# Optimization experiments

Hardware: AMD Instinct MI355X
Metric: run time of the kernel (lower is better)

Reference implementation:

```python
import math
import jax, jax.numpy as jnp
from jax import lax

D_MODEL = 1024
BATCH = 8
SEQ = 2048
DEPTH = 1
DEC_BATCH = 128
DEC_SEQ = 1

D_MIX = D_MODEL
C_CONV = D_MIX // 2
CONV_WIDTH = 31
DN_HEADS = 4
DN_DK = (D_MIX - C_CONV) // DN_HEADS
DN_DV = DN_DK
DN_QK = DN_HEADS * DN_DK
DN_V = DN_HEADS * DN_DV
QKV_COLS = 2 * DN_QK + DN_V
SHORT_CONV = 4
DN_CHUNK = 64
N_MEM = 256
MEM_HEADS = 4
MEM_HD = D_MODEL // MEM_HEADS
D_FF = -(-8 * D_MODEL // (3 * 256)) * 256

O_GLU_A = 0
O_GLU_B = C_CONV
O_QKV = 2 * C_CONV
O_Z = O_QKV + QKV_COLS
O_BETA = O_Z + DN_V
O_DECAY = O_BETA + DN_HEADS
IN_COLS = O_DECAY + DN_HEADS


def rms_norm(x, g, eps=1e-6):
    xf = x.astype(jnp.float32)
    y = xf * lax.rsqrt(jnp.mean(xf * xf, axis=-1, keepdims=True) + eps)
    return (y * g.astype(jnp.float32)).astype(x.dtype)


def layer_norm(x, g, b, eps=1e-5):
    xf = x.astype(jnp.float32)
    mu = jnp.mean(xf, axis=-1, keepdims=True)
    xc = xf - mu
    y = xc * lax.rsqrt(jnp.mean(xc * xc, axis=-1, keepdims=True) + eps)
    return (y * g.astype(jnp.float32) + b.astype(jnp.float32)).astype(x.dtype)


def l2_norm(x, eps=1e-6):
    return x * lax.rsqrt(jnp.sum(x * x, axis=-1, keepdims=True) + eps)


def causal_depthwise_conv(x, buf, w):
    xp = jnp.concatenate([buf.astype(x.dtype), x], axis=1)
    y = lax.conv_general_dilated(xp, w[:, None, :].astype(x.dtype), window_strides=(1,), padding='VALID',
                                 dimension_numbers=('NWC', 'WIO', 'NWC'), feature_group_count=x.shape[-1])
    return y, xp[:, xp.shape[1] - (w.shape[0] - 1):]


def gated_delta_chunked(q, k, v, g, beta, s0):
    bsz, seq = q.shape[0], q.shape[1]
    c = min(DN_CHUNK, seq)
    n = -(-seq // c)
    pad = n * c - seq
    if pad:
        padw = lambda t: jnp.pad(t, [(0, 0), (0, pad)] + [(0, 0)] * (t.ndim - 2))
        q, k, v, g, beta = padw(q), padw(k), padw(v), padw(g), padw(beta)

    def chunks(t):
        t = t.reshape((bsz, n, c) + t.shape[2:])
        return jnp.swapaxes(jnp.swapaxes(t, 0, 1), 2, 3)

    q, k, v, g, beta = chunks(q), chunks(k), chunks(v), chunks(g), chunks(beta)
    gc = jnp.cumsum(g, axis=-1)
    incl = jnp.tril(jnp.ones((c, c), dtype=bool))
    strict = jnp.tril(jnp.ones((c, c), dtype=bool), k=-1)
    decay = jnp.exp(jnp.where(incl, gc[..., :, None] - gc[..., None, :], -jnp.inf))
    kb = k * beta[..., None]
    lower = jnp.where(strict, jnp.einsum('nbhid,nbhjd->nbhij', kb, k) * decay, 0.0)
    a_mat = lower + jnp.eye(c, dtype=lower.dtype)
    u = lax.linalg.triangular_solve(a_mat, v * beta[..., None], left_side=True, lower=True, unit_diagonal=True)
    w = lax.linalg.triangular_solve(a_mat, kb * jnp.exp(gc)[..., None], left_side=True, lower=True,
                                    unit_diagonal=True)
    qk = jnp.where(incl, jnp.einsum('nbhid,nbhjd->nbhij', q, k) * decay, 0.0)

    def step(s, xs):
        q_i, k_i, u_i, w_i, g_i, qk_i = xs
        v_new = u_i - jnp.einsum('bhcd,bhde->bhce', w_i, s)
        o_i = (jnp.einsum('bhcd,bhde->bhce', q_i * jnp.exp(g_i)[..., None], s)
               + jnp.einsum('bhij,bhje->bhie', qk_i, v_new))
        g_last = g_i[..., -1]
        k_dec = k_i * jnp.exp(g_last[..., None] - g_i)[..., None]
        s = s * jnp.exp(g_last)[..., None, None] + jnp.einsum('bhcd,bhce->bhde', k_dec, v_new)
        return s, o_i

    s_fin, o = lax.scan(step, s0, (q, k, u, w, gc, qk))
    o = jnp.swapaxes(jnp.swapaxes(o, 2, 3), 0, 1).reshape(bsz, n * c, o.shape[2], o.shape[-1])[:, :seq]
    return o, s_fin


def parallel_mixer(h, conv_buf, sc_buf, s0, w_in, conv_w, conv_b, conv_ln_g, conv_ln_b, sc_w, a_log, dt_bias,
                   dn_norm, w_out):
    bsz, seq, _ = h.shape
    p = h @ w_in
    u = p[..., O_GLU_A:O_GLU_B] * jax.nn.sigmoid(p[..., O_GLU_B:O_QKV])
    c, new_conv_buf = causal_depthwise_conv(u, conv_buf, conv_w)
    c = jax.nn.silu(layer_norm(c + conv_b, conv_ln_g, conv_ln_b))
    qkv, new_sc_buf = causal_depthwise_conv(p[..., O_QKV:O_Z], sc_buf, sc_w)
    qkv = jax.nn.silu(qkv).astype(jnp.float32)
    q = l2_norm(qkv[..., :DN_QK].reshape(bsz, seq, DN_HEADS, DN_DK)) * (DN_DK ** -0.5)
    k = l2_norm(qkv[..., DN_QK:2 * DN_QK].reshape(bsz, seq, DN_HEADS, DN_DK))
    v = qkv[..., 2 * DN_QK:].reshape(bsz, seq, DN_HEADS, DN_DV)
    beta = jax.nn.sigmoid(p[..., O_BETA:O_DECAY].astype(jnp.float32))
    g = -jnp.exp(a_log.astype(jnp.float32)) * jax.nn.softplus(
        p[..., O_DECAY:IN_COLS].astype(jnp.float32) + dt_bias.astype(jnp.float32))
    o, s_new = gated_delta_chunked(q, k, v, g, beta, s0.astype(jnp.float32))
    z = p[..., O_Z:O_BETA].reshape(bsz, seq, DN_HEADS, DN_DV).astype(jnp.float32)
    o = rms_norm(o, dn_norm) * jax.nn.silu(z)
    d = o.reshape(bsz, seq, DN_V).astype(h.dtype)
    y = jnp.concatenate([c, d], axis=-1) @ w_out
    return y, new_conv_buf, new_sc_buf, s_new.astype(h.dtype)


def memory_kv(mem, norm_mem_kv, w_mk, w_mv):
    bsz, n_mem, _ = mem.shape
    m = rms_norm(mem, norm_mem_kv)
    k = (m @ w_mk).reshape(bsz, n_mem, MEM_HEADS, MEM_HD)
    v = (m @ w_mv).reshape(bsz, n_mem, MEM_HEADS, MEM_HD)
    return k, v


def memory_attend(h, mem_k, mem_v, w_mq, w_mo):
    bsz, seq, _ = h.shape
    q = (h @ w_mq).reshape(bsz, seq, MEM_HEADS, MEM_HD)
    s = jnp.einsum('blhd,bmhd->bhlm', q.astype(jnp.float32), mem_k.astype(jnp.float32)) * (MEM_HD ** -0.5)
    pr = jax.nn.softmax(s, axis=-1)
    o = jnp.einsum('bhlm,bmhd->blhd', pr, mem_v.astype(jnp.float32)).astype(h.dtype)
    return o.reshape(bsz, seq, MEM_HEADS * MEM_HD) @ w_mo


def swiglu(h, w_gate, w_up, w_down):
    return (jax.nn.silu(h @ w_gate) * (h @ w_up)) @ w_down


def decoder_layer(x, conv_buf, sc_buf, s0, mem_k, mem_v, norm_mix, w_in, conv_w, conv_b, conv_ln_g, conv_ln_b,
                  sc_w, a_log, dt_bias, dn_norm, w_out, norm_mem_q, w_mq, w_mo, norm_ffn, w_gate, w_up, w_down):
    y, conv_buf, sc_buf, s = parallel_mixer(rms_norm(x, norm_mix), conv_buf, sc_buf, s0, w_in, conv_w, conv_b,
                                            conv_ln_g, conv_ln_b, sc_w, a_log, dt_bias, dn_norm, w_out)
    x = x + y
    x = x + memory_attend(rms_norm(x, norm_mem_q), mem_k, mem_v, w_mq, w_mo)
    x = x + swiglu(rms_norm(x, norm_ffn), w_gate, w_up, w_down)
    return x, conv_buf, sc_buf, s


def setup_inputs(seed: int = 0) -> dict:
    key = jax.random.key(seed)
    ks = jax.random.split(key, 32)

    def nrm(k, shape, scale):
        return jax.random.normal(k, shape, jnp.float32) * scale

    def gain(k, shape):
        return 1.0 + 0.05 * jax.random.normal(k, shape, jnp.float32)

    dt = jnp.exp(jax.random.uniform(ks[10], (DEPTH, DN_HEADS), jnp.float32, math.log(1e-3), math.log(1e-1)))
    return {
        'x_prompt': nrm(ks[0], (BATCH, SEQ, D_MODEL), 1.0),
        'x_sample': nrm(ks[1], (DEC_BATCH, DEC_SEQ, D_MODEL), 1.0),
        'mem_prompt': nrm(ks[2], (BATCH, N_MEM, D_MODEL), 1.0),
        'cache_conv': nrm(ks[3], (DEPTH, DEC_BATCH, CONV_WIDTH - 1, C_CONV), 0.5),
        'state_short_conv': nrm(ks[4], (DEPTH, DEC_BATCH, SHORT_CONV - 1, QKV_COLS), 1.0),
        'state_delta': nrm(ks[5], (DEPTH, DEC_BATCH, DN_HEADS, DN_DK, DN_DV), 0.1),
        'cache_mem_k': nrm(ks[6], (DEPTH, DEC_BATCH, N_MEM, MEM_HEADS, MEM_HD), 1.0),
        'cache_mem_v': nrm(ks[7], (DEPTH, DEC_BATCH, N_MEM, MEM_HEADS, MEM_HD), 1.0),
        'norm_mix': gain(ks[8], (DEPTH, D_MODEL)),
        'w_in': nrm(ks[9], (DEPTH, D_MODEL, IN_COLS), D_MODEL ** -0.5),
        'conv_w': nrm(ks[11], (DEPTH, CONV_WIDTH, C_CONV), CONV_WIDTH ** -0.5),
        'conv_b': nrm(ks[12], (DEPTH, C_CONV), 0.02),
        'conv_ln_g': gain(ks[13], (DEPTH, C_CONV)),
        'conv_ln_b': nrm(ks[14], (DEPTH, C_CONV), 0.02),
        'sc_w': nrm(ks[15], (DEPTH, SHORT_CONV, QKV_COLS), SHORT_CONV ** -0.5),
        'a_log': jnp.log(jax.random.uniform(ks[16], (DEPTH, DN_HEADS), jnp.float32, 1.0, 16.0)),
        'dt_bias': dt + jnp.log(-jnp.expm1(-dt)),
        'dn_norm': gain(ks[17], (DEPTH, DN_DV)),
        'w_out': nrm(ks[18], (DEPTH, D_MIX, D_MODEL), D_MIX ** -0.5),
        'norm_mem_q': gain(ks[19], (DEPTH, D_MODEL)),
        'norm_mem_kv': gain(ks[20], (DEPTH, D_MODEL)),
        'w_mq': nrm(ks[21], (DEPTH, D_MODEL, MEM_HEADS * MEM_HD), D_MODEL ** -0.5),
        'w_mk': nrm(ks[22], (DEPTH, D_MODEL, MEM_HEADS * MEM_HD), D_MODEL ** -0.5),
        'w_mv': nrm(ks[23], (DEPTH, D_MODEL, MEM_HEADS * MEM_HD), D_MODEL ** -0.5),
        'w_mo': nrm(ks[24], (DEPTH, MEM_HEADS * MEM_HD, D_MODEL), (MEM_HEADS * MEM_HD) ** -0.5),
        'norm_ffn': gain(ks[25], (DEPTH, D_MODEL)),
        'w_gate': nrm(ks[26], (DEPTH, D_MODEL, D_FF), D_MODEL ** -0.5),
        'w_up': nrm(ks[27], (DEPTH, D_MODEL, D_FF), D_MODEL ** -0.5),
        'w_down': nrm(ks[28], (DEPTH, D_FF, D_MODEL), D_FF ** -0.5),
        'norm_f': gain(ks[29], (D_MODEL,)),
    }


def reference(x_prompt, x_sample, mem_prompt, cache_conv, state_short_conv, state_delta, cache_mem_k, cache_mem_v,
              norm_mix, w_in, conv_w, conv_b, conv_ln_g, conv_ln_b, sc_w, a_log, dt_bias, dn_norm, w_out,
              norm_mem_q, norm_mem_kv, w_mq, w_mk, w_mv, w_mo, norm_ffn, w_gate, w_up, w_down, norm_f):
    bp = x_prompt.shape[0]
    dt_ = x_prompt.dtype
    xp, xs = x_prompt, x_sample
    conv_p, sc_p, dl_p, mk_p, mv_p = [], [], [], [], []
    conv_s, sc_s, dl_s = [], [], []
    for l in range(DEPTH):
        lw = (norm_mix[l], w_in[l], conv_w[l], conv_b[l], conv_ln_g[l], conv_ln_b[l], sc_w[l], a_log[l],
              dt_bias[l], dn_norm[l], w_out[l], norm_mem_q[l], w_mq[l], w_mo[l], norm_ffn[l], w_gate[l],
              w_up[l], w_down[l])
        mk, mv = memory_kv(mem_prompt, norm_mem_kv[l], w_mk[l], w_mv[l])
        xp, cb, sb, st = decoder_layer(
            xp, jnp.zeros((bp, CONV_WIDTH - 1, C_CONV), dt_), jnp.zeros((bp, SHORT_CONV - 1, QKV_COLS), dt_),
            jnp.zeros((bp, DN_HEADS, DN_DK, DN_DV), dt_), mk, mv, *lw)
        conv_p.append(cb); sc_p.append(sb); dl_p.append(st); mk_p.append(mk); mv_p.append(mv)
        xs, cb, sb, st = decoder_layer(xs, cache_conv[l], state_short_conv[l], state_delta[l], cache_mem_k[l],
                                       cache_mem_v[l], *lw)
        conv_s.append(cb); sc_s.append(sb); dl_s.append(st)
    y_prompt = rms_norm(xp, norm_f)
    y_sample = rms_norm(xs, norm_f)
    return (y_prompt, y_sample, jnp.stack(conv_p), jnp.stack(sc_p), jnp.stack(dl_p), jnp.stack(mk_p),
            jnp.stack(mv_p), jnp.stack(conv_s), jnp.stack(sc_s), jnp.stack(dl_s))
```

## Files before the change

kernel.hip:

```cpp
#include <hip/hip_runtime.h>
#include <cstdio>
#include <cstdint>
#define MK_PER_PHASE 0
namespace pg8 {
#define PG8_LAS __attribute__((address_space(3)))
typedef unsigned short bf16_t;
typedef short bf16x8 __attribute__((ext_vector_type(8)));
typedef float f32x4 __attribute__((ext_vector_type(4)));
typedef unsigned u32x4 __attribute__((ext_vector_type(4)));
constexpr int BM = 256, BK = 64, HALF = 128, HTB = HALF * BK * 2  , STAGE_BYTES = 8 * HTB, NXCD = 8, WGM = 8;

__host__ __device__ __forceinline__ int lds_byte(int r, int c) { const int st = (r >> 4) * 2 + (c >> 5), rr = r & 15, cc = c & 31, ob = rr * 64 + cc * 2; return st * 1024 + (ob ^ (((ob >> 9) & 1) << 5)); }
__host__ __device__ __forceinline__ void stage_rc(int b, int& R, int& C) { const int st = b / 1024, sb = b % 1024, swz = sb ^ (((sb >> 9) & 1) << 5); R = (st >> 1) * 16 + swz / 64; C = (st & 1) * 32 + (swz % 64) / 2; }
__host__ __device__ __forceinline__ int perm32(int rho) { const int n = rho >> 4, i = rho & 15; return 8 * (i >> 2) + 4 * n + (i & 3); }

struct Unit { int pm, pn; };
struct Gemm { const bf16_t* A; const bf16_t* Bt; int M, N, K; };

struct StaticOrder {
    int nM, nN, nwg, G, c;
    __host__ __device__ __forceinline__ void init(int M, int N, int G_, int c_) { nM = M / BM; nN = N / BM; nwg = nM * nN; G = G_; c = c_; }
    __host__ __device__ __forceinline__ bool next(int i, Unit& u) const {
        const long L = (long)i * G + c; if (L >= nwg) return false;
        int wgid = (int)L; { const int q = nwg / NXCD, r = nwg % NXCD, xcd = wgid % NXCD, off = wgid / NXCD; wgid = (xcd < r ? xcd * (q + 1) : r * (q + 1) + (xcd - r) * q) + off; }
// ... 63 lines not shown
                    const int col = c0 + bj * HALF;
                    const f32x4 a = acc[ai][bj][m][0], b = acc[ai][bj][m][1];
                    *(f32x4*)(outp + (size_t)row * 1024 + col) = a; *(f32x4*)(outp + (size_t)row * 1024 + col + 4) = b;
                    const u32x4 w = pk8(a, b);
                    if (!isv) *(u32x4*)(KB + (size_t)row * 1024 + col) = w;
                    else {
                        bf16_t* vp = VT + (size_t)col * 2048 + row;
                        vp[0 * 2048] = (bf16_t)(w.x & 0xffffu); vp[1 * 2048] = (bf16_t)(w.x >> 16); vp[2 * 2048] = (bf16_t)(w.y & 0xffffu); vp[3 * 2048] = (bf16_t)(w.y >> 16);
                        vp[4 * 2048] = (bf16_t)(w.z & 0xffffu); vp[5 * 2048] = (bf16_t)(w.z >> 16); vp[6 * 2048] = (bf16_t)(w.w & 0xffffu); vp[7 * 2048] = (bf16_t)(w.w >> 16);
                    }
                }
            }
    }
};

template <bool WRITE_BF> struct EpiRes {
    static constexpr bool PERM = true, AFTER_DRAIN = false;
    const float* base_main; const float* base_tail;
    int load_limit, store_limit;
    float* out; bf16_t* outb; float* ss;
    __device__ __forceinline__ void operator()(const f32x4 (&acc)[2][2][4][2], const Unit& u, int wr, int wc, int fr, int fq) const {
        const int row0 = u.pm * BM + wr * 64 + fr; const int col0 = u.pn * BM + wc * 32 + 8 * fq;
        const float* bp = (u.pm >= 64) ? base_tail - (size_t)MPROMPT * 1024 : base_main;
#pragma unroll
        for (int ai = 0; ai < 2; ++ai)
#pragma unroll
            for (int m = 0; m < 4; ++m) {
                const int row = row0 + ai * HALF + m * 16; const size_t off = (size_t)row * 1024 + col0;
                float s = 0.f;
#pragma unroll
                for (int bj = 0; bj < 2; ++bj) {
                    f32x4 b0 = (f32x4){0.f, 0.f, 0.f, 0.f}, b1 = b0;
                    if (row < load_limit) { b0 = *(const f32x4*)(bp + off + bj * HALF); b1 = *(const f32x4*)(bp + off + bj * HALF + 4); }
                    const f32x4 v0 = acc[ai][bj][m][0] + b0, v1 = acc[ai][bj][m][1] + b1;
                    s += (v0[0] * v0[0] + v0[1] * v0[1]) + (v0[2] * v0[2] + v0[3] * v0[3]) + (v1[0] * v1[0] + v1[1] * v1[1]) + (v1[2] * v1[2] + v1[3] * v1[3]);
                    if (row < store_limit) { *(f32x4*)(out + off + bj * HALF) = v0; *(f32x4*)(out + off + bj * HALF + 4) = v1; }
                    if (WRITE_BF) *(u32x4*)(outb + off + bj * HALF) = pk8(v0, v1);
                }
                s += __shfl_xor(s, 16); s += __shfl_xor(s, 32);
                if (fq == 0) atomicAdd(ss + row, s);
            }
    }
};

struct EpiQ {
    static constexpr bool PERM = true, AFTER_DRAIN = false;
    bf16_t* Q; const float* ss; float c2;
    __device__ __forceinline__ void operator()(const f32x4 (&acc)[2][2][4][2], const Unit& u, int wr, int wc, int fr, int fq) const {
        const int row0 = u.pm * BM + wr * 64 + fr; const int col0 = u.pn * BM + wc * 32 + 8 * fq;
#pragma unroll
        for (int ai = 0; ai < 2; ++ai)
#pragma unroll
            for (int m = 0; m < 4; ++m) {
                const int row = row0 + ai * HALF + m * 16;
                const float rs = __builtin_amdgcn_rsqf(ss[row] * (1.f / 1024.f) + RMS_EPS) * c2;
#pragma unroll
// ... 12 lines not shown
#pragma unroll
            for (int m = 0; m < 4; ++m) {
                const int row = row0 + ai * HALF + m * 16;
                const float rs = __builtin_amdgcn_rsqf(ss[row] * (1.f / 1024.f) + RMS_EPS);
                f32x4 v0, v1;
#pragma unroll
                for (int i = 0; i < 4; ++i) { v0[i] = silu(acc[ai][0][m][0][i] * rs) * (acc[ai][1][m][0][i] * rs); v1[i] = silu(acc[ai][0][m][1][i] * rs) * (acc[ai][1][m][1][i] * rs); }
                *(u32x4*)(T + (size_t)row * 2816 + ch0) = pk8(v0, v1);
            }
    }
};


struct EpiResNorm {
    static constexpr bool PERM = true, AFTER_DRAIN = true;
    const float* base; float* out; const float* gain; float* xbuf; unsigned* cnt; unsigned* tmo;
    __device__ __forceinline__ void fused(f32x4 (&acc)[2][2][4][2], const Unit& u, int wr, int wc, int fr, int fq, PG8_LAS unsigned char* lds, int wid, int lane) const {
        PG8_LAS float* P = (PG8_LAS float*)lds;
        PG8_LAS float* S = (PG8_LAS float*)(lds + 4096);
        PG8_LAS unsigned* flag = (PG8_LAS unsigned*)(lds + 4096 + 1024);
        const int row0 = u.pm * BM + wr * 64 + fr; const int col0 = u.pn * BM + wc * 32 + 8 * fq;
#pragma unroll
        for (int ai = 0; ai < 2; ++ai)
#pragma unroll
            for (int m = 0; m < 4; ++m) {
                const size_t off = (size_t)(row0 + ai * HALF + m * 16) * 1024 + col0; float s = 0.f;
#pragma unroll
                for (int bj = 0; bj < 2; ++bj) {
                    const f32x4 v0 = acc[ai][bj][m][0] + *(const f32x4*)(base + off + bj * HALF), v1 = acc[ai][bj][m][1] + *(const f32x4*)(base + off + bj * HALF + 4);
                    acc[ai][bj][m][0] = v0; acc[ai][bj][m][1] = v1;
                    s += (v0[0] * v0[0] + v0[1] * v0[1]) + (v0[2] * v0[2] + v0[3] * v0[3]) + (v1[0] * v1[0] + v1[1] * v1[1]) + (v1[2] * v1[2] + v1[3] * v1[3]);
                }
                s += __shfl_xor(s, 16); s += __shfl_xor(s, 32);
                if (fq == 0) P[(ai * HALF + wr * 64 + m * 16 + fr) * 4 + wc] = s;
                if (m & 1) asm volatile("" ::: "memory");
            }
        asm volatile("s_waitcnt lgkmcnt(0)" ::: "memory"); __builtin_amdgcn_s_barrier(); asm volatile("" ::: "memory");
        const int row = wid * 64 + lane;
        if (wid < 4) {
            const float t = (P[row * 4 + 0] + P[row * 4 + 1]) + (P[row * 4 + 2] + P[row * 4 + 3]);
            __hip_atomic_store(xbuf + (size_t)(u.pm * BM + row) * 4 + u.pn, t, __ATOMIC_RELAXED, __HIP_MEMORY_SCOPE_AGENT);
            asm volatile("s_waitcnt vmcnt(0)" ::: "memory");
            if (lane == 0) __hip_atomic_fetch_add(cnt + 64 * u.pm, 1u, __ATOMIC_RELAXED, __HIP_MEMORY_SCOPE_AGENT);
        }
        if (wid == 0) {
            unsigned spins = 0; bool dead = false;
            while ((unsigned)__builtin_amdgcn_readfirstlane(__hip_atomic_load(cnt + 64 * u.pm, __ATOMIC_RELAXED, __HIP_MEMORY_SCOPE_AGENT)) < 16u) {
                __builtin_amdgcn_s_sleep(2);
                if (++spins > (1u << 22)) { dead = true; if (lane == 0) __hip_atomic_store(tmo, 1u, __ATOMIC_RELAXED, __HIP_MEMORY_SCOPE_AGENT); break; }
            }
            __builtin_amdgcn_fence(__ATOMIC_ACQUIRE, "agent");
// ... 860 lines not shown
}

__device__ __forceinline__ void attn_issue(const Args& A, Frame& F, int st, int b, int h, LAS unsigned char* slot) {
    const bf16* KB = (const bf16*)(A.ws + WS_KB); const bf16* VT = (const bf16*)(A.ws + WS_VT);
#pragma unroll
    for (int it = 0; it < 4; ++it) {
        const int idx = it * 512 + F.tid; const bf16* src;
        if (st < 4) { const int r = idx >> 5, p = idx & 31, c = p ^ (r & 15); src = KB + (size_t)(b * NMEM + 64 * st + r) * DM + h * MHD + 8 * c; }
        else { const int r = idx >> 3, p = idx & 7, c = p ^ ((r >> 1) & 7); src = VT + (size_t)(h * MHD + r) * (NB * NMEM) + b * NMEM + 64 * (st - 4) + 8 * c; }
        __builtin_amdgcn_global_load_lds((const unsigned*)src, (LAS unsigned*)(slot + it * 8192 + F.wave * 1024), 16, 0, 0);
    }
}
__device__ __forceinline__ void attn_unit(const Args& A, Frame& F, int rt, int h) {
    using pg8::f32x4;
    const int b = rt >> 4; const int fr = F.lane & 15, fq = F.lane >> 4;
    const bf16* Q = (const bf16*)(A.ws + WS_RB); bf16* AO = (bf16*)(A.ws + WS_RE);
    const size_t qoff = (size_t)(rt * 128 + F.wave * 16 + fr) * DM + h * MHD;
    const bf16* qrow = Q + qoff; bf16* orow = AO + qoff;
    LAS unsigned char* L = F.lds + RING_OFF;
    bf16x8 qf[8];
#pragma unroll
    for (int ks = 0; ks < 8; ++ks) qf[ks] = *(const GAS bf16x8*)(qrow + 32 * ks + 8 * fq);
    attn_issue(A, F, 0, b, h, L); attn_issue(A, F, 1, b, h, L + 32768);
    f32x4 sacc[16];
#pragma unroll
    for (int st = 0; st < 4; ++st) {
        asm volatile("s_waitcnt vmcnt(4)" ::: "memory");
        __builtin_amdgcn_s_barrier(); asm volatile("" ::: "memory");
        attn_issue(A, F, st + 2, b, h, L + ((st + 2) & 3) * 32768);
        const LAS unsigned char* slot = L + (st & 3) * 32768;
#pragma unroll
// ... 27 lines not shown
        const LAS unsigned char* slot = L + (st & 3) * 32768; const int t = st - 4;
#pragma unroll
        for (int db = 0; db < 16; ++db) { const int row = 16 * db + fr; const int sw = (row >> 1) & 7;
#pragma unroll
            for (int s2 = 0; s2 < 2; ++s2) { const int c = 4 * s2 + (fq >> 1);
                const v2u lo = *(const LAS v2u*)(slot + row * 128 + ((c ^ sw) << 4) + 8 * (fq & 1)), hi = *(const LAS v2u*)(slot + row * 128 + (((c + 2) ^ sw) << 4) + 8 * (fq & 1));
                v4u aw; aw.x = lo.x; aw.y = lo.y; aw.z = hi.x; aw.w = hi.y;
                oacc[db] = __builtin_amdgcn_mfma_f32_16x16x32_bf16(__builtin_bit_cast(bf16x8, aw), pb[2 * t + s2], oacc[db], 0, 0, 0); } }
    }
    const float inv = 1.f / lsum;
#pragma unroll
    for (int db = 0; db < 16; ++db) { v2u w; w.x = pk2(oacc[db][0] * inv, oacc[db][1] * inv); w.y = pk2(oacc[db][2] * inv, oacc[db][3] * inv); *(GAS v2u*)(orow + 16 * db + 4 * fq) = w; }
    LDS_WAIT(); __builtin_amdgcn_s_barrier(); asm volatile("" ::: "memory");
}
__device__ __forceinline__ void attn_sample(const Args& A, Frame& F, int s, int h) {
    const bf16* qrow = (const bf16*)(A.ws + WS_RB) + (size_t)(MP + s) * DM + h * MHD; bf16* orow = (bf16*)(A.ws + WS_RE) + (size_t)(MP + s) * DM + h * MHD;
    const float* Kc = A.in[I_CMK] + (size_t)s * NMEM * DM + h * MHD; const float* Vc = A.in[I_CMV] + (size_t)s * NMEM * DM + h * MHD;
    LAS float* pl = (LAS float*)(F.lds + RING_OFF); LAS float* wred = pl + 256; LAS float* ored = pl + 512;
    float q[4]; { const v2u x = *(const GAS v2u*)(qrow + 4 * F.lane); q[0] = bflo(x.x); q[1] = bfhi(x.x); q[2] = bflo(x.y); q[3] = bfhi(x.y); }
    float myscore = 0.f;
#pragma unroll 8
    for (int i = 0; i < 32; ++i) { const f32x4 kv = *(const GAS f32x4*)(Kc + (size_t)(32 * F.wave + i) * DM + 4 * F.lane);
        const float d = wave_sum((kv[0] * q[0] + kv[1] * q[1]) + (kv[2] * q[2] + kv[3] * q[3])); if (F.lane == i) myscore = d; }
    float m = wave_max(F.lane < 32 ? myscore : -3.0e38f);
    if (F.lane == 0) wred[F.wave] = m;
    __syncthreads();
    float gm = wred[0];
#pragma unroll
    for (int i = 1; i < 8; ++i) gm = fmaxf(gm, wred[i]);
    const float p = (F.lane < 32) ? __builtin_amdgcn_exp2f(myscore - gm) : 0.f;
    if (F.lane < 32) pl[32 * F.wave + F.lane] = p;
    const float ws_ = wave_sum(p);
    if (F.lane == 0) wred[8 + F.wave] = ws_;
    __syncthreads();
    float tot = 0.f;
#pragma unroll
    for (int i = 0; i < 8; ++i) tot += wred[8 + i];
    f32x4 acc = (f32x4){0.f, 0.f, 0.f, 0.f};
#pragma unroll 8
    for (int i = 0; i < 32; ++i) { const f32x4 vv = *(const GAS f32x4*)(Vc + (size_t)(32 * F.wave + i) * DM + 4 * F.lane); const float pi = pl[32 * F.wave + i]; acc = acc + vv * pi; }
    *(LAS f32x4*)(ored + F.wave * 256 + 4 * F.lane) = acc;
    __syncthreads();
    if (F.tid < 256) { float o = 0.f;
#pragma unroll
        for (int w = 0; w < 8; ++w) o += ored[w * 256 + F.tid];
        orow[F.tid] = (bf16)(pk2(o / tot, 0.f) & 0xffffu); }
    __syncthreads();
}


typedef unsigned v2u_ __attribute__((ext_vector_type(2)));
template <int NKS, class Epi>
__device__ __forceinline__ void small_gemm_item(const Frame& F, const bf16* Arow0, const bf16* Bt, int pn, int j, int rq, const Epi& E) {
    using pg8::f32x4;
    constexpr int K = NKS * 256;
    const int fr = F.lane & 15, fq = F.lane >> 4;
    const bf16* ap = Arow0 + (size_t)(32 * rq + fr) * K + F.wave * (K / 8) + 8 * fq;
    const bf16* b0 = Bt + (size_t)(256 * pn + 16 * j + fr) * K + F.wave * (K / 8) + 8 * fq; const bf16* b1 = b0 + (size_t)128 * K;
    bf16x8 a0[NKS], a1[NKS], x0[NKS], x1[NKS];
#pragma unroll
    for (int u = 0; u < NKS; ++u) { a0[u] = *(const GAS bf16x8*)(ap + 32 * u); a1[u] = *(const GAS bf16x8*)(ap + (size_t)16 * K + 32 * u); x0[u] = *(const GAS bf16x8*)(b0 + 32 * u); x1[u] = *(const GAS bf16x8*)(b1 + 32 * u); }
    __builtin_amdgcn_sched_barrier(0);
    f32x4 c00 = (f32x4){0.f, 0.f, 0.f, 0.f}, c01 = c00, c10 = c00, c11 = c00;
#pragma unroll
// ... 9 lines not shown
#pragma unroll
        for (int w = 0; w < 8; ++w) { sA = sA + red[(w * 4 + 2 * F.wave) * 64 + F.lane]; sB = sB + red[(w * 4 + 2 * F.wave + 1) * 64 + F.lane]; }
        E(32 * rq + 16 * F.wave + fr, pn, j, fq, sA, sB);
    }
    __syncthreads();
}
__device__ __forceinline__ v2u_ pk4(const pg8::f32x4& a) { v2u_ w; w.x = pk2(a[0], a[1]); w.y = pk2(a[2], a[3]); return w; }
struct SEpiIn { bf16* PBs;
    __device__ __forceinline__ void operator()(int m, int pn, int j, int fq, const pg8::f32x4& a, const pg8::f32x4& b) const {
        if (pn < 4) { pg8::f32x4 v;
#pragma unroll
            for (int i = 0; i < 4; ++i) v[i] = a[i] * sigm(b[i]);
            *(GAS v2u_*)(PBs + (size_t)m * PBLD + 128 * pn + 16 * j + 4 * fq) = pk4(v); }
        else { bf16* rp = PBs + (size_t)m * PBLD + 256 * pn - 512 + 16 * j + 4 * fq; *(GAS v2u_*)rp = pk4(a); *(GAS v2u_*)(rp + 128) = pk4(b); }
    } };
template <bool WRITE_BF> struct SEpiRes { const float* base; float* out; bf16* outb; float* ss;
    __device__ __forceinline__ void operator()(int m, int pn, int j, int fq, const pg8::f32x4& a, const pg8::f32x4& b) const {
        const size_t off = (size_t)m * DM + 256 * pn + 16 * j + 4 * fq;
        const pg8::f32x4 v0 = a + *(const GAS pg8::f32x4*)(base + off), v1 = b + *(const GAS pg8::f32x4*)(base + off + 128);
        *(GAS pg8::f32x4*)(out + off) = v0; *(GAS pg8::f32x4*)(out + off + 128) = v1;
        if (WRITE_BF) { *(GAS v2u_*)(outb + off) = pk4(v0); *(GAS v2u_*)(outb + off + 128) = pk4(v1); }
        float s = (v0[0] * v0[0] + v0[1] * v0[1]) + (v0[2] * v0[2] + v0[3] * v0[3]) + (v1[0] * v1[0] + v1[1] * v1[1]) + (v1[2] * v1[2] + v1[3] * v1[3]);
        s += __shfl_xor(s, 16); s += __shfl_xor(s, 32);
        if (fq == 0) atomicAdd(ss + m, s);
    } };
struct SEpiQ { bf16* Qs; const float* ss; float c2;
    __device__ __forceinline__ void operator()(int m, int pn, int j, int fq, const pg8::f32x4& a, const pg8::f32x4& b) const {
        const float rs = __builtin_amdgcn_rsqf(ss[m] * (1.f / 1024.f) + RMS_EPS) * c2; bf16* rp = Qs + (size_t)m * DM + 256 * pn + 16 * j + 4 * fq;
        *(GAS v2u_*)rp = pk4(a * rs); *(GAS v2u_*)(rp + 128) = pk4(b * rs);
    } };
struct SEpiGU { bf16* Ts; const float* ss;
    __device__ __forceinline__ void operator()(int m, int pn, int j, int fq, const pg8::f32x4& a, const pg8::f32x4& b) const {
        const float rs = __builtin_amdgcn_rsqf(ss[m] * (1.f / 1024.f) + RMS_EPS); pg8::f32x4 v;
#pragma unroll
        for (int i = 0; i < 4; ++i) v[i] = silu(a[i] * rs) * (b[i] * rs);
        *(GAS v2u_*)(Ts + (size_t)m * DFF + 128 * pn + 16 * j + 4 * fq) = pk4(v);
// ... 32 lines not shown
#if 1
    const int lo = args.ph_lo, hi = args.ph_hi;
    const bool rep = (args.li != 0);
#define REPK(k) (rep && lo == (k))
#ifdef ONLY_PH
#define IN(k) ((k) == ONLY_PH && lo <= (k) && (k) < hi)
#else
#define IN(k) (lo <= (k) && (k) < hi)
#endif
#else
#define REPK(k) false
#define IN(k) true
#endif
#define BOTH(k) (IN(k) && IN((k) + 1))
#define PH_PTRS unsigned char* const ws = args.ws; bf16* const RA = (bf16*)(ws + WS_RA); bf16* const RB = (bf16*)(ws + WS_RB); bf16* const RC = (bf16*)(ws + WS_RC); \
    float* const X1 = (float*)(ws + WS_RD); bf16* const X1B = (bf16*)(ws + WS_RE); float* const X2 = (float*)(ws + WS_RF); \
    float* const SS1 = (float*)(ws + WS_CTL) + CW_SS1; float* const SS2 = (float*)(ws + WS_CTL) + CW_SS2; float* const SS3 = (float*)(ws + WS_CTL) + CW_SS3; float* const SSD = (float*)(ws + WS_CTL) + 163840; \
    (void)RA; (void)RB; (void)RC; (void)X1; (void)X1B; (void)X2; (void)SS1; (void)SS2; (void)SS3; (void)SSD;

    if (IN(0)) { p0_prologue(A, F); if (BOTH(0)) GRID_BAR(); }
    if (IN(1)) { PH_PTRS
        { pg8::Gemm g{RB, (const bf16*)(ws + WS_WIN), MP, 3072, DM}; pg8::StaticOrder S; S.init(MP, 3072, F.G, (int)blockIdx.x);
          pg8::EpiIn E{RA};
          pg8::gemm_phase<pg8::EpiIn, pg8::StaticOrder, true, true>(F.lds + RING_OFF, g, S, E); }
        { const SEpiIn E{RA + (size_t)MP * PBLD};
          for (int i = F.G - 1 - (int)blockIdx.x; i < 96 * 4; i += F.G) small_gemm_item<4>(F, RB + (size_t)MP * DM, (const bf16*)(ws + WS_WIN), i >> 5, (i >> 2) & 7, i & 3, E); }
        if (BOTH(1)) GRID_BAR();
    }
    if (IN(2)) {
        for (int it = F.vcu; it < 256; it += F.G) { const int b = it >> 5, tile = it & 31; conv_tile(A, F, b, tile); VM_WAIT(); __syncthreads();
            _Pragma("unroll 1") for (int h = 0; h < NH; ++h) d1_chunk(A, F, (b * NH + h) * 32 + tile); }
        for (int s = F.G - 1 - F.vcu; s < DEC; s += F.G) sample_mixer(A, F, s);
        if (BOTH(2)) GRID_BAR();
    }
    if (IN(3)) { PH_PTRS
        for (int u = F.vcu; u < 256; u += F.G) scan_unit(A, F, u >> 5, (u >> 3) & 3, u & 7);
        { const SEpiRes<true> SE{A.in[I_XS], (float*)(ws + WS_X1S), X1B + (size_t)MP * DM, (REPK(3) ? SSD : SS1) + MP};
          for (int i = F.G - 1 - (int)blockIdx.x; i < 32 * 4; i += F.G) small_gemm_item<4>(F, RB + (size_t)MP * DM, (const bf16*)(ws + WS_WOUT), i >> 5, (i >> 2) & 7, i & 3, SE); }
        if (BOTH(3)) GRID_BAR();
    }
    if (IN(4)) { PH_PTRS
        if ((int)blockIdx.x < 64 && F.G > 64) {
            pg8::Gemm g{(const bf16*)(ws + WS_MEMN), (const bf16*)(ws + WS_WMKV), NB * NMEM, 2048, DM}; pg8::StaticOrder S; S.init(NB * NMEM, 2048, 64, (int)blockIdx.x);
            pg8::EpiKV E{A.out + OUT_MKP, A.out + OUT_MVP, (bf16*)(ws + WS_KB), (bf16*)(ws + WS_VT)};
            pg8::gemm_phase<pg8::EpiKV, pg8::StaticOrder, true, true>(F.lds + RING_OFF, g, S, E);
        } else ogate_phase(A, F, (int)blockIdx.x - 64, F.G - 64);
        { const SEpiQ SE{RB + (size_t)MP * DM, SS1 + MP, ATT_C2};
          for (int i = F.G - 1 - (int)blockIdx.x; i < 32 * 4; i += F.G) small_gemm_item<4>(F, X1B + (size_t)MP * DM, (const bf16*)(ws + WS_WMQ), i >> 5, (i >> 2) & 7, i & 3, SE); }
        if (BOTH(4)) GRID_BAR();
    }
    if (IN(5)) { PH_PTRS
        pg8::Gemm g{RB, (const bf16*)(ws + WS_WOUT), MP, DM, DM}; pg8::StaticOrder S; S.init(MP, DM, F.G, (int)blockIdx.x);
        pg8::EpiRes<true> E{A.in[I_XP], A.in[I_XS], MV, MR, X1, X1B, REPK(5) ? SSD : SS1};
        pg8::gemm_phase<pg8::EpiRes<true>, pg8::StaticOrder, true, true>(F.lds + RING_OFF, g, S, E);
        for (int it = F.vcu; it < DEC * NH; it += F.G) attn_sample(A, F, it >> 2, it & 3);
        if (BOTH(5)) GRID_BAR();
    }
    if (IN(6)) { PH_PTRS
        pg8::Gemm g{X1B, (const bf16*)(ws + WS_WMQ), MP, DM, DM}; pg8::StaticOrder S; S.init(MP, DM, F.G, (int)blockIdx.x);
        pg8::EpiQ E{RB, SS1, ATT_C2};
        pg8::gemm_phase<pg8::EpiQ, pg8::StaticOrder, true, true>(F.lds + RING_OFF, g, S, E);
        { pg8::Unit u; _Pragma("unroll 1") for (int i = 0; i < 2 * 64; ++i) { if (!S.next(i >> 1, u)) break; attn_unit(A, F, 2 * u.pm + (i & 1), u.pn); } }
        { const SEpiRes<true> SE{(const float*)(ws + WS_X1S), X2 + (size_t)MP * DM, RC + (size_t)MP * DM, (REPK(6) ? SSD : SS2) + MP};
          for (int i = F.G - 1 - (int)blockIdx.x; i < 32 * 4; i += F.G) small_gemm_item<4>(F, X1B + (size_t)MP * DM, (const bf16*)(ws + WS_WMO), i >> 5, (i >> 2) & 7, i & 3, SE); }
        if (BOTH(6)) GRID_BAR();
    }
    if (IN(7)) { PH_PTRS
        pg8::Gemm g{X1B, (const bf16*)(ws + WS_WMO), MP, DM, DM}; pg8::StaticOrder S; S.init(MP, DM, F.G, (int)blockIdx.x);
        pg8::EpiRes<true> E{X1, X1, MR, MR, X2, RC, REPK(7) ? SSD : SS2};
        pg8::gemm_phase<pg8::EpiRes<true>, pg8::StaticOrder, true, true>(F.lds + RING_OFF, g, S, E);
        { const SEpiGU SE{RA + (size_t)MP * DFF, SS2 + MP};
          for (int i = F.G - 1 - (int)blockIdx.x; i < 176 * 4; i += F.G) small_gemm_item<4>(F, RC + (size_t)MP * DM, (const bf16*)(ws + WS_WGU), i >> 5, (i >> 2) & 7, i & 3, SE); }
        if (BOTH(7)) GRID_BAR();
    }
    if (IN(8)) { PH_PTRS
        pg8::Gemm g{RC, (const bf16*)(ws + WS_WGU), MP, 2 * DFF, DM}; pg8::StaticOrder S; S.init(MP, 2 * DFF, F.G, (int)blockIdx.x);
        pg8::EpiGU E{RA, SS2};
        pg8::gemm_phase<pg8::EpiGU, pg8::StaticOrder, true, true>(F.lds + RING_OFF, g, S, E);
        { const SEpiRes<false> SE{X2 + (size_t)MP * DM, A.out + (size_t)MP * DM, nullptr, (REPK(8) ? SSD : SS3) + MP};
          for (int i = F.G - 1 - (int)blockIdx.x; i < 32 * 4; i += F.G) small_gemm_item<11>(F, RA + (size_t)MP * DFF, (const bf16*)(ws + WS_WDN), i >> 5, (i >> 2) & 7, i & 3, SE); }
        if (BOTH(8)) GRID_BAR();
    }
    if (IN(9)) { PH_PTRS
        final_norm_phase(A, F);
        pg8::Gemm g{RA, (const bf16*)(ws + WS_WDN), MP, DM, DFF}; pg8::StaticOrder S; S.init(MP, DM, F.G, (int)blockIdx.x);
        pg8::EpiResNorm E{X2, A.out, A.in[I_NF], (float*)(ws + WS_XBUF), (unsigned*)(ws + WS_CTL) + CW_PANEL, (unsigned*)(ws + WS_CTL) + CW_TMO};
        pg8::gemm_phase<pg8::EpiResNorm, pg8::StaticOrder, false, true>(F.lds + RING_OFF, g, S, E);
    }
#undef IN
#undef BOTH
}

extern "C" void kernel_launch(void* const* d_in, const int* in_sizes, int n_in, void* d_out, int out_size, void* d_ws, size_t ws_size, hipStream_t stream) {
    static int grid = 0;
    if (grid == 0) {
        if (n_in != 30 || in_sizes[0] != MP * DM || (size_t)out_size != OUT_END || ws_size < WS_END) {
            fprintf(stderr, "kernel_launch: unexpected shapes: n_in %d, in0 %d, out %d, ws %zu (need >= %zu); nothing launched\n", n_in, n_in > 0 ? in_sizes[0] : -1, out_size, ws_size, (size_t)WS_END); grid = -1; return; }
        int dev = 0, cus = 0, per_cu = 0;
        if (hipGetDevice(&dev) != hipSuccess || hipDeviceGetAttribute(&cus, hipDeviceAttributeMultiprocessorCount, dev) != hipSuccess) { fprintf(stderr, "kernel_launch: device query failed\n"); grid = -1; return; }
        if (hipFuncSetAttribute((const void*)hymba_fwd, hipFuncAttributeMaxDynamicSharedMemorySize, LDS_BYTES) != hipSuccess) { fprintf(stderr, "kernel_launch: hipFuncSetAttribute failed\n"); grid = -1; return; }
        if (hipOccupancyMaxActiveBlocksPerMultiprocessor(&per_cu, (const void*)hymba_fwd, NWAVES * 64, LDS_BYTES) != hipSuccess || per_cu < 1)
// ... 31 lines not shown
```

Baseline: 934.1 us.

## Keep residual stream in bf16, restructure sample attention, overlap attention with GEMM

The residual stream between sublayers is now stored only as bf16 (X1B/RC) instead of both fp32 and bf16 copies. Residual epilogues read the bf16 base, which removes the fp32 stores and halves the residual load traffic. The epilogues prefetch all residual values ahead of a sched barrier so the loads overlap. Sample memory attention is rewritten so each wave preloads K/V rows into registers with 16-lane partial dot products, and half the blocks run it before the out-projection GEMM to spread load. Rounding the residual to bf16 between sublayers costs some precision, and debug probe hooks are added.

```diff
diff --git a/kernel.hip b/kernel.hip
--- a/kernel.hip
+++ b/kernel.hip
@@ -101,32 +101,36 @@
     }
 };
 
-template <bool WRITE_BF> struct EpiRes {
+__device__ __forceinline__ f32x4 bf4lo(unsigned a, unsigned b) { return (f32x4){__uint_as_float(a << 16), __uint_as_float(a & 0xffff0000u), __uint_as_float(b << 16), __uint_as_float(b & 0xffff0000u)}; }
+template <bool BASE_F32> struct EpiRes {
     static constexpr bool PERM = true, AFTER_DRAIN = false;
-    const float* base_main; const float* base_tail;
-    int load_limit, store_limit;
-    float* out; bf16_t* outb; float* ss;
+    const float* basef; const bf16_t* baseb; bf16_t* outb; float* ss;
     __device__ __forceinline__ void operator()(const f32x4 (&acc)[2][2][4][2], const Unit& u, int wr, int wc, int fr, int fq) const {
         const int row0 = u.pm * BM + wr * 64 + fr; const int col0 = u.pn * BM + wc * 32 + 8 * fq;
-        const float* bp = (u.pm >= 64) ? base_tail - (size_t)MPROMPT * 1024 : base_main;
-#pragma unroll
-        for (int ai = 0; ai < 2; ++ai)
+#pragma unroll
+        for (int ai = 0; ai < 2; ++ai) {
+            f32x4 pre[4][2][2];
+#pragma unroll
+            for (int m = 0; m < 4; ++m)
+#pragma unroll
+                for (int bj = 0; bj < 2; ++bj) { const size_t off = (size_t)(row0 + ai * HALF + m * 16) * 1024 + col0 + bj * HALF;
+                    if (BASE_F32) { pre[m][bj][0] = *(const f32x4*)(basef + off); pre[m][bj][1] = *(const f32x4*)(basef + off + 4); }
+                    else { const u32x4 w = *(const u32x4*)(baseb + off); pre[m][bj][0] = bf4lo(w.x, w.y); pre[m][bj][1] = bf4lo(w.z, w.w); } }
+            __builtin_amdgcn_sched_barrier(0);
 #pragma unroll
             for (int m = 0; m < 4; ++m) {
                 const int row = row0 + ai * HALF + m * 16; const size_t off = (size_t)row * 1024 + col0;
                 float s = 0.f;
 #pragma unroll
                 for (int bj = 0; bj < 2; ++bj) {
-                    f32x4 b0 = (f32x4){0.f, 0.f, 0.f, 0.f}, b1 = b0;
-                    if (row < load_limit) { b0 = *(const f32x4*)(bp + off + bj * HALF); b1 = *(const f32x4*)(bp + off + bj * HALF + 4); }
-                    const f32x4 v0 = acc[ai][bj][m][0] + b0, v1 = acc[ai][bj][m][1] + b1;
+                    const f32x4 v0 = acc[ai][bj][m][0] + pre[m][bj][0], v1 = acc[ai][bj][m][1] + pre[m][bj][1];
                     s += (v0[0] * v0[0] + v0[1] * v0[1]) + (v0[2] * v0[2] + v0[3] * v0[3]) + (v1[0] * v1[0] + v1[1] * v1[1]) + (v1[2] * v1[2] + v1[3] * v1[3]);
-                    if (row < store_limit) { *(f32x4*)(out + off + bj * HALF) = v0; *(f32x4*)(out + off + bj * HALF + 4) = v1; }
-                    if (WRITE_BF) *(u32x4*)(outb + off + bj * HALF) = pk8(v0, v1);
+                    *(u32x4*)(outb + off + bj * HALF) = pk8(v0, v1);
                 }
                 s += __shfl_xor(s, 16); s += __shfl_xor(s, 32);
                 if (fq == 0) atomicAdd(ss + row, s);
             }
+        }
     }
 };
 
@@ -169,27 +173,33 @@
 
 struct EpiResNorm {
     static constexpr bool PERM = true, AFTER_DRAIN = true;
-    const float* base; float* out; const float* gain; float* xbuf; unsigned* cnt; unsigned* tmo;
+    const bf16_t* base; float* out; const float* gain; float* xbuf; unsigned* cnt; unsigned* tmo;
     __device__ __forceinline__ void fused(f32x4 (&acc)[2][2][4][2], const Unit& u, int wr, int wc, int fr, int fq, PG8_LAS unsigned char* lds, int wid, int lane) const {
         PG8_LAS float* P = (PG8_LAS float*)lds;
         PG8_LAS float* S = (PG8_LAS float*)(lds + 4096);
         PG8_LAS unsigned* flag = (PG8_LAS unsigned*)(lds + 4096 + 1024);
         const int row0 = u.pm * BM + wr * 64 + fr; const int col0 = u.pn * BM + wc * 32 + 8 * fq;
 #pragma unroll
-        for (int ai = 0; ai < 2; ++ai)
+        for (int ai = 0; ai < 2; ++ai) {
+            f32x4 pre[4][2][2];
+#pragma unroll
+            for (int m = 0; m < 4; ++m)
+#pragma unroll
+                for (int bj = 0; bj < 2; ++bj) { const size_t off = (size_t)(row0 + ai * HALF + m * 16) * 1024 + col0 + bj * HALF; const u32x4 w = *(const u32x4*)(base + off); pre[m][bj][0] = bf4lo(w.x, w.y); pre[m][bj][1] = bf4lo(w.z, w.w); }
+            __builtin_amdgcn_sched_barrier(0);
 #pragma unroll
             for (int m = 0; m < 4; ++m) {
-                const size_t off = (size_t)(row0 + ai * HALF + m * 16) * 1024 + col0; float s = 0.f;
+                float s = 0.f;
 #pragma unroll
                 for (int bj = 0; bj < 2; ++bj) {
-                    const f32x4 v0 = acc[ai][bj][m][0] + *(const f32x4*)(base + off + bj * HALF), v1 = acc[ai][bj][m][1] + *(const f32x4*)(base + off + bj * HALF + 4);
+                    const f32x4 v0 = acc[ai][bj][m][0] + pre[m][bj][0], v1 = acc[ai][bj][m][1] + pre[m][bj][1];
                     acc[ai][bj][m][0] = v0; acc[ai][bj][m][1] = v1;
                     s += (v0[0] * v0[0] + v0[1] * v0[1]) + (v0[2] * v0[2] + v0[3] * v0[3]) + (v1[0] * v1[0] + v1[1] * v1[1]) + (v1[2] * v1[2] + v1[3] * v1[3]);
                 }
                 s += __shfl_xor(s, 16); s += __shfl_xor(s, 32);
                 if (fq == 0) P[(ai * HALF + wr * 64 + m * 16 + fr) * 4 + wc] = s;
-                if (m & 1) asm volatile("" ::: "memory");
             }
+        }
         asm volatile("s_waitcnt lgkmcnt(0)" ::: "memory"); __builtin_amdgcn_s_barrier(); asm volatile("" ::: "memory");
         const int row = wid * 64 + lane;
         if (wid < 4) {
@@ -1080,7 +1090,7 @@
 __device__ __forceinline__ void attn_unit(const Args& A, Frame& F, int rt, int h) {
     using pg8::f32x4;
     const int b = rt >> 4; const int fr = F.lane & 15, fq = F.lane >> 4;
-    const bf16* Q = (const bf16*)(A.ws + WS_RB); bf16* AO = (bf16*)(A.ws + WS_RE);
+    const bf16* Q = (const bf16*)(A.ws + WS_RB); bf16* AO = (bf16*)(A.ws + WS_RD);
     const size_t qoff = (size_t)(rt * 128 + F.wave * 16 + fr) * DM + h * MHD;
     const bf16* qrow = Q + qoff; bf16* orow = AO + qoff;
     LAS unsigned char* L = F.lds + RING_OFF;
@@ -1138,32 +1148,59 @@
     LDS_WAIT(); __builtin_amdgcn_s_barrier(); asm volatile("" ::: "memory");
 }
 __device__ __forceinline__ void attn_sample(const Args& A, Frame& F, int s, int h) {
-    const bf16* qrow = (const bf16*)(A.ws + WS_RB) + (size_t)(MP + s) * DM + h * MHD; bf16* orow = (bf16*)(A.ws + WS_RE) + (size_t)(MP + s) * DM + h * MHD;
-    const float* Kc = A.in[I_CMK] + (size_t)s * NMEM * DM + h * MHD; const float* Vc = A.in[I_CMV] + (size_t)s * NMEM * DM + h * MHD;
+    const bf16* qrow = (const bf16*)(A.ws + WS_RB) + (size_t)(MP + s) * DM + h * MHD; bf16* orow = (bf16*)(A.ws + WS_RD) + (size_t)(MP + s) * DM + h * MHD;
+    const int g = F.lane >> 4, dl = F.lane & 15;
+    const float* Kc = A.in[I_CMK] + (size_t)s * NMEM * DM + h * MHD + (size_t)(32 * F.wave + g) * DM + 4 * dl;
+    const float* Vc = A.in[I_CMV] + (size_t)s * NMEM * DM + h * MHD + (size_t)(32 * F.wave + g) * DM + 4 * dl;
     LAS float* pl = (LAS float*)(F.lds + RING_OFF); LAS float* wred = pl + 256; LAS float* ored = pl + 512;
-    float q[4]; { const v2u x = *(const GAS v2u*)(qrow + 4 * F.lane); q[0] = bflo(x.x); q[1] = bfhi(x.x); q[2] = bflo(x.y); q[3] = bfhi(x.y); }
-    float myscore = 0.f;
-#pragma unroll 8
-    for (int i = 0; i < 32; ++i) { const f32x4 kv = *(const GAS f32x4*)(Kc + (size_t)(32 * F.wave + i) * DM + 4 * F.lane);
-        const float d = wave_sum((kv[0] * q[0] + kv[1] * q[1]) + (kv[2] * q[2] + kv[3] * q[3])); if (F.lane == i) myscore = d; }
-    float m = wave_max(F.lane < 32 ? myscore : -3.0e38f);
+    f32x4 kv[8][4];
+#pragma unroll
+    for (int it = 0; it < 8; ++it)
+#pragma unroll
+        for (int i = 0; i < 4; ++i) kv[it][i] = *(const GAS f32x4*)(Kc + (size_t)(4 * it) * DM + 64 * i);
+    f32x4 q[4];
+#pragma unroll
+    for (int i = 0; i < 4; ++i) { const v2u x = *(const GAS v2u*)(qrow + 64 * i + 4 * dl); q[i] = (f32x4){bflo(x.x), bfhi(x.x), bflo(x.y), bfhi(x.y)}; }
+    __builtin_amdgcn_sched_barrier(0);
+    float myscore = -3.0e38f;
+#pragma unroll
+    for (int it = 0; it < 8; ++it) { float d = 0.f;
+#pragma unroll
+        for (int i = 0; i < 4; ++i) d += (kv[it][i][0] * q[i][0] + kv[it][i][1] * q[i][1]) + (kv[it][i][2] * q[i][2] + kv[it][i][3] * q[i][3]);
+        d += __shfl_xor(d, 1); d += __shfl_xor(d, 2); d += __shfl_xor(d, 4); d += __shfl_xor(d, 8);
+        if (dl == it) myscore = d; }
+#pragma unroll
+    for (int it = 0; it < 8; ++it)
+#pragma unroll
+        for (int i = 0; i < 4; ++i) kv[it][i] = *(const GAS f32x4*)(Vc + (size_t)(4 * it) * DM + 64 * i);
+    const float m = wave_max(myscore);
     if (F.lane == 0) wred[F.wave] = m;
     __syncthreads();
     float gm = wred[0];
 #pragma unroll
     for (int i = 1; i < 8; ++i) gm = fmaxf(gm, wred[i]);
-    const float p = (F.lane < 32) ? __builtin_amdgcn_exp2f(myscore - gm) : 0.f;
-    if (F.lane < 32) pl[32 * F.wave + F.lane] = p;
+    const float p = (dl < 8) ? __builtin_amdgcn_exp2f(myscore - gm) : 0.f;
+    if (dl < 8) pl[32 * F.wave + 4 * dl + g] = p;
     const float ws_ = wave_sum(p);
     if (F.lane == 0) wred[8 + F.wave] = ws_;
     __syncthreads();
     float tot = 0.f;
 #pragma unroll
     for (int i = 0; i < 8; ++i) tot += wred[8 + i];
-    f32x4 acc = (f32x4){0.f, 0.f, 0.f, 0.f};
-#pragma unroll 8
-    for (int i = 0; i < 32; ++i) { const f32x4 vv = *(const GAS f32x4*)(Vc + (size_t)(32 * F.wave + i) * DM + 4 * F.lane); const float pi = pl[32 * F.wave + i]; acc = acc + vv * pi; }
-    *(LAS f32x4*)(ored + F.wave * 256 + 4 * F.lane) = acc;
+    f32x4 acc[4];
+#pragma unroll
+    for (int i = 0; i < 4; ++i) acc[i] = (f32x4){0.f, 0.f, 0.f, 0.f};
+#pragma unroll
+    for (int it = 0; it < 8; ++it) { const float pi = pl[32 * F.wave + 4 * it + g];
+#pragma unroll
+        for (int i = 0; i < 4; ++i) acc[i] = acc[i] + kv[it][i] * pi; }
+#pragma unroll
+    for (int i = 0; i < 4; ++i)
+#pragma unroll
+        for (int e = 0; e < 4; ++e) { float v = acc[i][e]; v += __shfl_xor(v, 16); v += __shfl_xor(v, 32); acc[i][e] = v; }
+    if (g == 0) {
+#pragma unroll
+        for (int i = 0; i < 4; ++i) *(LAS f32x4*)(ored + F.wave * 256 + 64 * i + 4 * dl) = acc[i]; }
     __syncthreads();
     if (F.tid < 256) { float o = 0.f;
 #pragma unroll
@@ -1171,7 +1208,6 @@
         orow[F.tid] = (bf16)(pk2(o / tot, 0.f) & 0xffffu); }
     __syncthreads();
 }
-
 
 typedef unsigned v2u_ __attribute__((ext_vector_type(2)));
 template <int NKS, class Epi>
@@ -1211,12 +1247,15 @@
             *(GAS v2u_*)(PBs + (size_t)m * PBLD + 128 * pn + 16 * j + 4 * fq) = pk4(v); }
         else { bf16* rp = PBs + (size_t)m * PBLD + 256 * pn - 512 + 16 * j + 4 * fq; *(GAS v2u_*)rp = pk4(a); *(GAS v2u_*)(rp + 128) = pk4(b); }
     } };
-template <bool WRITE_BF> struct SEpiRes { const float* base; float* out; bf16* outb; float* ss;
+template <int MODE> struct SEpiRes { const float* basef; const bf16* baseb; float* outf; bf16* outb; float* ss;
     __device__ __forceinline__ void operator()(int m, int pn, int j, int fq, const pg8::f32x4& a, const pg8::f32x4& b) const {
         const size_t off = (size_t)m * DM + 256 * pn + 16 * j + 4 * fq;
-        const pg8::f32x4 v0 = a + *(const GAS pg8::f32x4*)(base + off), v1 = b + *(const GAS pg8::f32x4*)(base + off + 128);
-        *(GAS pg8::f32x4*)(out + off) = v0; *(GAS pg8::f32x4*)(out + off + 128) = v1;
-        if (WRITE_BF) { *(GAS v2u_*)(outb + off) = pk4(v0); *(GAS v2u_*)(outb + off + 128) = pk4(v1); }
+        pg8::f32x4 b0, b1;
+        if (MODE == 0) { b0 = *(const GAS pg8::f32x4*)(basef + off); b1 = *(const GAS pg8::f32x4*)(basef + off + 128); }
+        else { const v2u_ w0 = *(const GAS v2u_*)(baseb + off), w1 = *(const GAS v2u_*)(baseb + off + 128); b0 = pg8::bf4lo(w0.x, w0.y); b1 = pg8::bf4lo(w1.x, w1.y); }
+        const pg8::f32x4 v0 = a + b0, v1 = b + b1;
+        if (MODE == 2) { *(GAS pg8::f32x4*)(outf + off) = v0; *(GAS pg8::f32x4*)(outf + off + 128) = v1; }
+        else { *(GAS v2u_*)(outb + off) = pk4(v0); *(GAS v2u_*)(outb + off + 128) = pk4(v1); }
         float s = (v0[0] * v0[0] + v0[1] * v0[1]) + (v0[2] * v0[2] + v0[3] * v0[3]) + (v1[0] * v1[0] + v1[1] * v1[1]) + (v1[2] * v1[2] + v1[3] * v1[3]);
         s += __shfl_xor(s, 16); s += __shfl_xor(s, 32);
         if (fq == 0) atomicAdd(ss + m, s);
@@ -1279,9 +1318,9 @@
 #endif
 #define BOTH(k) (IN(k) && IN((k) + 1))
 #define PH_PTRS unsigned char* const ws = args.ws; bf16* const RA = (bf16*)(ws + WS_RA); bf16* const RB = (bf16*)(ws + WS_RB); bf16* const RC = (bf16*)(ws + WS_RC); \
-    float* const X1 = (float*)(ws + WS_RD); bf16* const X1B = (bf16*)(ws + WS_RE); float* const X2 = (float*)(ws + WS_RF); \
+    bf16* const AO = (bf16*)(ws + WS_RD); bf16* const X1B = (bf16*)(ws + WS_RE); \
     float* const SS1 = (float*)(ws + WS_CTL) + CW_SS1; float* const SS2 = (float*)(ws + WS_CTL) + CW_SS2; float* const SS3 = (float*)(ws + WS_CTL) + CW_SS3; float* const SSD = (float*)(ws + WS_CTL) + 163840; \
-    (void)RA; (void)RB; (void)RC; (void)X1; (void)X1B; (void)X2; (void)SS1; (void)SS2; (void)SS3; (void)SSD;
+    (void)RA; (void)RB; (void)RC; (void)AO; (void)X1B; (void)SS1; (void)SS2; (void)SS3; (void)SSD;
 
     if (IN(0)) { p0_prologue(A, F); if (BOTH(0)) GRID_BAR(); }
     if (IN(1)) { PH_PTRS
@@ -1293,14 +1332,25 @@
         if (BOTH(1)) GRID_BAR();
     }
     if (IN(2)) {
-        for (int it = F.vcu; it < 256; it += F.G) { const int b = it >> 5, tile = it & 31; conv_tile(A, F, b, tile); VM_WAIT(); __syncthreads();
+        for (int it = F.vcu; it < 256; it += F.G) { const int b = it >> 5, tile = it & 31;
+#ifdef PROBE_PH
+            if (!(args.pad & 1))
+#endif
+            conv_tile(A, F, b, tile);
+            VM_WAIT(); __syncthreads();
+#ifdef PROBE_PH
+            if (!(args.pad & 2))
+#endif
             _Pragma("unroll 1") for (int h = 0; h < NH; ++h) d1_chunk(A, F, (b * NH + h) * 32 + tile); }
+#ifdef PROBE_PH
+        if (!(args.pad & 4))
+#endif
         for (int s = F.G - 1 - F.vcu; s < DEC; s += F.G) sample_mixer(A, F, s);
         if (BOTH(2)) GRID_BAR();
     }
     if (IN(3)) { PH_PTRS
         for (int u = F.vcu; u < 256; u += F.G) scan_unit(A, F, u >> 5, (u >> 3) & 3, u & 7);
-        { const SEpiRes<true> SE{A.in[I_XS], (float*)(ws + WS_X1S), X1B + (size_t)MP * DM, (REPK(3) ? SSD : SS1) + MP};
+        { const SEpiRes<0> SE{A.in[I_XS], nullptr, nullptr, X1B + (size_t)MP * DM, (REPK(3) ? SSD : SS1) + MP};
           for (int i = F.G - 1 - (int)blockIdx.x; i < 32 * 4; i += F.G) small_gemm_item<4>(F, RB + (size_t)MP * DM, (const bf16*)(ws + WS_WOUT), i >> 5, (i >> 2) & 7, i & 3, SE); }
         if (BOTH(3)) GRID_BAR();
     }
@@ -1315,10 +1365,12 @@
         if (BOTH(4)) GRID_BAR();
     }
     if (IN(5)) { PH_PTRS
-        pg8::Gemm g{RB, (const bf16*)(ws + WS_WOUT), MP, DM, DM}; pg8::StaticOrder S; S.init(MP, DM, F.G, (int)blockIdx.x);
-        pg8::EpiRes<true> E{A.in[I_XP], A.in[I_XS], MV, MR, X1, X1B, REPK(5) ? SSD : SS1};
-        pg8::gemm_phase<pg8::EpiRes<true>, pg8::StaticOrder, true, true>(F.lds + RING_OFF, g, S, E);
-        for (int it = F.vcu; it < DEC * NH; it += F.G) attn_sample(A, F, it >> 2, it & 3);
+        const bool stream_first = (((int)blockIdx.x >> 3) & 1) != 0;
+        if (stream_first) { _Pragma("unroll 1") for (int it = F.vcu; it < DEC * NH; it += F.G) attn_sample(A, F, it >> 2, it & 3); }
+        { pg8::Gemm g{RB, (const bf16*)(ws + WS_WOUT), MP, DM, DM}; pg8::StaticOrder S; S.init(MP, DM, F.G, (int)blockIdx.x);
+          pg8::EpiRes<true> E{A.in[I_XP], nullptr, X1B, REPK(5) ? SSD : SS1};
+          pg8::gemm_phase<pg8::EpiRes<true>, pg8::StaticOrder, true, true>(F.lds + RING_OFF, g, S, E); }
+        if (!stream_first) { _Pragma("unroll 1") for (int it = F.vcu; it < DEC * NH; it += F.G) attn_sample(A, F, it >> 2, it & 3); }
         if (BOTH(5)) GRID_BAR();
     }
     if (IN(6)) { PH_PTRS
@@ -1326,14 +1378,14 @@
         pg8::EpiQ E{RB, SS1, ATT_C2};
         pg8::gemm_phase<pg8::EpiQ, pg8::StaticOrder, true, true>(F.lds + RING_OFF, g, S, E);
         { pg8::Unit u; _Pragma("unroll 1") for (int i = 0; i < 2 * 64; ++i) { if (!S.next(i >> 1, u)) break; attn_unit(A, F, 2 * u.pm + (i & 1), u.pn); } }
-        { const SEpiRes<true> SE{(const float*)(ws + WS_X1S), X2 + (size_t)MP * DM, RC + (size_t)MP * DM, (REPK(6) ? SSD : SS2) + MP};
-          for (int i = F.G - 1 - (int)blockIdx.x; i < 32 * 4; i += F.G) small_gemm_item<4>(F, X1B + (size_t)MP * DM, (const bf16*)(ws + WS_WMO), i >> 5, (i >> 2) & 7, i & 3, SE); }
+        { const SEpiRes<1> SE{nullptr, X1B + (size_t)MP * DM, nullptr, RC + (size_t)MP * DM, (REPK(6) ? SSD : SS2) + MP};
+          for (int i = F.G - 1 - (int)blockIdx.x; i < 32 * 4; i += F.G) small_gemm_item<4>(F, AO + (size_t)MP * DM, (const bf16*)(ws + WS_WMO), i >> 5, (i >> 2) & 7, i & 3, SE); }
         if (BOTH(6)) GRID_BAR();
     }
     if (IN(7)) { PH_PTRS
-        pg8::Gemm g{X1B, (const bf16*)(ws + WS_WMO), MP, DM, DM}; pg8::StaticOrder S; S.init(MP, DM, F.G, (int)blockIdx.x);
-        pg8::EpiRes<true> E{X1, X1, MR, MR, X2, RC, REPK(7) ? SSD : SS2};
-        pg8::gemm_phase<pg8::EpiRes<true>, pg8::StaticOrder, true, true>(F.lds + RING_OFF, g, S, E);
+        pg8::Gemm g{AO, (const bf16*)(ws + WS_WMO), MP, DM, DM}; pg8::StaticOrder S; S.init(MP, DM, F.G, (int)blockIdx.x);
+        pg8::EpiRes<false> E{nullptr, X1B, RC, REPK(7) ? SSD : SS2};
+        pg8::gemm_phase<pg8::EpiRes<false>, pg8::StaticOrder, true, true>(F.lds + RING_OFF, g, S, E);
         { const SEpiGU SE{RA + (size_t)MP * DFF, SS2 + MP};
           for (int i = F.G - 1 - (int)blockIdx.x; i < 176 * 4; i += F.G) small_gemm_item<4>(F, RC + (size_t)MP * DM, (const bf16*)(ws + WS_WGU), i >> 5, (i >> 2) & 7, i & 3, SE); }
         if (BOTH(7)) GRID_BAR();
@@ -1342,14 +1394,14 @@
         pg8::Gemm g{RC, (const bf16*)(ws + WS_WGU), MP, 2 * DFF, DM}; pg8::StaticOrder S; S.init(MP, 2 * DFF, F.G, (int)blockIdx.x);
         pg8::EpiGU E{RA, SS2};
         pg8::gemm_phase<pg8::EpiGU, pg8::StaticOrder, true, true>(F.lds + RING_OFF, g, S, E);
-        { const SEpiRes<false> SE{X2 + (size_t)MP * DM, A.out + (size_t)MP * DM, nullptr, (REPK(8) ? SSD : SS3) + MP};
+        { const SEpiRes<2> SE{nullptr, RC + (size_t)MP * DM, A.out + (size_t)MP * DM, nullptr, (REPK(8) ? SSD : SS3) + MP};
           for (int i = F.G - 1 - (int)blockIdx.x; i < 32 * 4; i += F.G) small_gemm_item<11>(F, RA + (size_t)MP * DFF, (const bf16*)(ws + WS_WDN), i >> 5, (i >> 2) & 7, i & 3, SE); }
         if (BOTH(8)) GRID_BAR();
     }
     if (IN(9)) { PH_PTRS
         final_norm_phase(A, F);
         pg8::Gemm g{RA, (const bf16*)(ws + WS_WDN), MP, DM, DFF}; pg8::StaticOrder S; S.init(MP, DM, F.G, (int)blockIdx.x);
-        pg8::EpiResNorm E{X2, A.out, A.in[I_NF], (float*)(ws + WS_XBUF), (unsigned*)(ws + WS_CTL) + CW_PANEL, (unsigned*)(ws + WS_CTL) + CW_TMO};
+        pg8::EpiResNorm E{RC, A.out, A.in[I_NF], (float*)(ws + WS_XBUF), (unsigned*)(ws + WS_CTL) + CW_PANEL, (unsigned*)(ws + WS_CTL) + CW_TMO};
         pg8::gemm_phase<pg8::EpiResNorm, pg8::StaticOrder, false, true>(F.lds + RING_OFF, g, S, E);
     }
 #undef IN
```

After: 881.9 us. 1.06x faster.
